# Kernel optimization log

Measured on AMD Instinct MI355X. Metric: run time of the kernel, lower is better.

## Reference

```python
"""Hybrid chunk-causal streaming encoder: one inference step for two request groups that share weights.

Layer pattern (DEPTH = 4): even layers run mixers A (chunked gMLP spatial gating, 8 heads) and
B (multi-scale trailing pooling, 4 channel groups) as parallel head groups behind one combined
input projection and one output projection. Odd layers run C (Conformer convolution module) and
D (short gated width-3 convolution) the same way. Every layer is followed by a squared-ReLU MLP.
Pre-RMSNorm before each sub-layer, plain residual adds, final RMSNorm.

Inputs:
  x_prompt      (BATCH, SEQ, D_MODEL)          first SEQ frames of BATCH new streams (positions 0..SEQ-1)
  x_sample      (DEC_BATCH, DEC_SEQ, D_MODEL)  next frames of running streams (positions PAST_LEN..)
  state_pool    (N_EVEN, DEC_BATCH, 15, B_WIDTH)  last 15 pooling-input rows per even layer
  state_conv_c  (N_ODD, DEC_BATCH, 30, C_WIDTH)   last 30 GLU-output rows (width-31 conv) per odd layer
  state_conv_d  (N_ODD, DEC_BATCH, 2, D_WIDTH)    last 2 gated rows (width-3 conv) per odd layer
  followed by all weights.

Output tuple:
  y_prompt        (BATCH, SEQ, D_MODEL)
  y_sample        (DEC_BATCH, DEC_SEQ, D_MODEL)
  new_pool_p      (N_EVEN, BATCH, 15, B_WIDTH)
  new_conv_c_p    (N_ODD, BATCH, 30, C_WIDTH)
  new_conv_d_p    (N_ODD, BATCH, 2, D_WIDTH)
  new_a_v_s       (N_EVEN, DEC_BATCH, DEC_SEQ, A_WIDTH)  normalised v rows of the new 128-block
  new_pool_s      (N_EVEN, DEC_BATCH, 15, B_WIDTH)
  new_conv_c_s    (N_ODD, DEC_BATCH, 30, C_WIDTH)
  new_conv_d_s    (N_ODD, DEC_BATCH, 2, D_WIDTH)
"""
import jax, jax.numpy as jnp
from jax import lax

D_MODEL = 1024
BATCH = 2
SEQ = 8192
DEPTH = 4
DEC_BATCH = 32
DEC_SEQ = 64
PAST_LEN = 4096

CHUNK = 64
N_EVEN = DEPTH - DEPTH // 2
N_ODD = DEPTH // 2
A_HEADS = 8
A_HEAD_DIM = D_MODEL // 16
A_WIDTH = A_HEADS * A_HEAD_DIM
A_BLOCK = 128
POOL_WINDOWS = (2, 4, 8, 16)
B_GROUPS = len(POOL_WINDOWS)
B_GROUP_DIM = D_MODEL // 8
B_WIDTH = B_GROUPS * B_GROUP_DIM
POOL_HIST = max(POOL_WINDOWS) - 1
C_WIDTH = D_MODEL // 2
C_KERNEL = 31
D_WIDTH = D_MODEL // 2
D_KERNEL = 3
EVEN_IN = 2 * A_WIDTH + B_WIDTH
ODD_IN = 2 * C_WIDTH + 3 * D_WIDTH
MIX_WIDTH = A_WIDTH + B_WIDTH
D_FF = 4 * D_MODEL
EPS = 1e-6


def rms_norm(x, g):
    xf = x.astype(jnp.float32)
    y = xf * lax.rsqrt(jnp.mean(xf * xf, axis=-1, keepdims=True) + EPS)
    return (y * g.astype(jnp.float32)).astype(x.dtype)


def layer_norm(x, g, b):
    xf = x.astype(jnp.float32)
    mu = jnp.mean(xf, axis=-1, keepdims=True)
    xc = xf - mu
    y = xc * lax.rsqrt(jnp.mean(xc * xc, axis=-1, keepdims=True) + EPS)
    return (y * g.astype(jnp.float32) + b.astype(jnp.float32)).astype(x.dtype)


def causal_dwconv(x_ext, w):
    c = w.shape[1]
    return lax.conv_general_dilated(
        x_ext, w[:, None, :].astype(x_ext.dtype), window_strides=(1,), padding="VALID",
        dimension_numbers=("NWC", "WIO", "NWC"), feature_group_count=c)


def chunk_gating(u, v, w_s, b_s):
    n, t = v.shape[0], v.shape[1]
    nb = -(-t // A_BLOCK)
    pad = nb * A_BLOCK - t
    vp = jnp.pad(v, ((0, 0), (0, pad), (0, 0), (0, 0))).reshape(n, nb, A_BLOCK, A_HEADS, A_HEAD_DIM)
    cidx = jnp.arange(A_BLOCK) // CHUNK
    mask = (cidx[None, :] <= cidx[:, None]).astype(w_s.dtype)
    mixed = jnp.einsum("hij,nbjhc->nbihc", w_s * mask[None], vp)
    mixed = mixed + b_s.T[None, None, :, :, None]
    mixed = mixed.reshape(n, nb * A_BLOCK, A_HEADS, A_HEAD_DIM)[:, :t]
    return u * mixed


def multiscale_pool(xb_ext, pos0):
    n, te, _ = xb_ext.shape
    t = te - POOL_HIST
    xf = xb_ext.astype(jnp.float32)
    csum = jnp.concatenate([jnp.zeros((n, 1, B_WIDTH), jnp.float32), jnp.cumsum(xf, axis=1)], axis=1)
    pos = pos0 + jnp.arange(t)
    outs = []
    for g, w in enumerate(POOL_WINDOWS):
        cg = csum[..., g * B_GROUP_DIM:(g + 1) * B_GROUP_DIM]
        end = cg[:, POOL_HIST + 1:POOL_HIST + 1 + t]
        start = cg[:, POOL_HIST + 1 - w:POOL_HIST + 1 - w + t]
        cnt = jnp.minimum(w, pos + 1).astype(jnp.float32)[None, :, None]
        outs.append((end - start) / cnt)
    return jnp.concatenate(outs, axis=-1) - xf[:, POOL_HIST:]


def even_mixer(h, pos0, hist_pool, w_in, w_out, a_w_s, a_b_s, a_ln_g, a_ln_b, b_pool_w, b_scale):
    n, t, _ = h.shape
    z = h @ w_in
    a = jax.nn.gelu(z[..., :2 * A_WIDTH])
    u = a[..., :A_WIDTH]
    v = layer_norm(a[..., A_WIDTH:], a_ln_g, a_ln_b)
    ya = chunk_gating(u.reshape(n, t, A_HEADS, A_HEAD_DIM), v.reshape(n, t, A_HEADS, A_HEAD_DIM),
                      a_w_s, a_b_s).reshape(n, t, A_WIDTH)
    xb_ext = jnp.concatenate([hist_pool.astype(z.dtype), z[..., 2 * A_WIDTH:]], axis=1)
    pooled = multiscale_pool(xb_ext, pos0).astype(h.dtype).reshape(n, t, B_GROUPS, B_GROUP_DIM)
    yb = jnp.einsum("ntgc,gcd->ntgd", pooled, b_pool_w).reshape(n, t, B_WIDTH) * b_scale
    y = jnp.concatenate([ya, yb], axis=-1) @ w_out
    return y, v, xb_ext[:, -POOL_HIST:]


def odd_mixer(h, hist_c, hist_d, w_in, w_out, c_conv_w, c_conv_b, c_ln_g, c_ln_b, d_conv_w):
    z = h @ w_in
    c_in = z[..., :C_WIDTH] * jax.nn.sigmoid(z[..., C_WIDTH:2 * C_WIDTH])
    c_ext = jnp.concatenate([hist_c.astype(z.dtype), c_in], axis=1)
    c = causal_dwconv(c_ext, c_conv_w) + c_conv_b
    c = jax.nn.silu(layer_norm(c, c_ln_g, c_ln_b))
    o = 2 * C_WIDTH
    gate_b = z[..., o:o + D_WIDTH]
    gate_c = z[..., o + D_WIDTH:o + 2 * D_WIDTH]
    xt = z[..., o + 2 * D_WIDTH:]
    d_ext = jnp.concatenate([hist_d.astype(z.dtype), gate_c * xt], axis=1)
    d = gate_b * causal_dwconv(d_ext, d_conv_w)
    y = jnp.concatenate([c, d], axis=-1) @ w_out
    return y, c_ext[:, -(C_KERNEL - 1):], d_ext[:, -(D_KERNEL - 1):]


def trunk(x, pos0, hist_pool, hist_c, hist_d, norm_mix_g, norm_ffn_g, final_norm_g,
          w_in_even, w_out_even, a_w_s, a_b_s, a_ln_g, a_ln_b, b_pool_w, b_scale,
          w_in_odd, w_out_odd, c_conv_w, c_conv_b, c_ln_g, c_ln_b, d_conv_w, w_ff1, w_ff2):
    vs, pools, cs, ds = [], [], [], []
    for layer in range(DEPTH):
        i = layer // 2
        h = rms_norm(x, norm_mix_g[layer])
        if layer % 2 == 0:
            y, v_rows, pool_rows = even_mixer(h, pos0, hist_pool[i], w_in_even[i], w_out_even[i],
                                              a_w_s[i], a_b_s[i], a_ln_g[i], a_ln_b[i],
                                              b_pool_w[i], b_scale[i])
            vs.append(v_rows)
            pools.append(pool_rows)
        else:
            y, c_rows, d_rows = odd_mixer(h, hist_c[i], hist_d[i], w_in_odd[i], w_out_odd[i],
                                          c_conv_w[i], c_conv_b[i], c_ln_g[i], c_ln_b[i], d_conv_w[i])
            cs.append(c_rows)
            ds.append(d_rows)
        x = x + y
        h = rms_norm(x, norm_ffn_g[layer])
        x = x + jnp.square(jax.nn.relu(h @ w_ff1[layer])) @ w_ff2[layer]
    return rms_norm(x, final_norm_g), jnp.stack(vs), jnp.stack(pools), jnp.stack(cs), jnp.stack(ds)


def setup_inputs(seed: int = 0) -> dict:
    key = jax.random.key(seed)
    ks = jax.random.split(key, 32)
    f32 = jnp.float32

    def nrm(k, shape, scale):
        return jax.random.normal(k, shape, f32) * scale

    return {
        "x_prompt": nrm(ks[0], (BATCH, SEQ, D_MODEL), 1.0),
        "x_sample": nrm(ks[1], (DEC_BATCH, DEC_SEQ, D_MODEL), 1.0),
        "state_pool": nrm(ks[2], (N_EVEN, DEC_BATCH, POOL_HIST, B_WIDTH), 1.0),
        "state_conv_c": nrm(ks[3], (N_ODD, DEC_BATCH, C_KERNEL - 1, C_WIDTH), 0.5),
        "state_conv_d": nrm(ks[4], (N_ODD, DEC_BATCH, D_KERNEL - 1, D_WIDTH), 1.0),
        "norm_mix_g": 1.0 + nrm(ks[5], (DEPTH, D_MODEL), 0.05),
        "norm_ffn_g": 1.0 + nrm(ks[6], (DEPTH, D_MODEL), 0.05),
        "final_norm_g": 1.0 + nrm(ks[7], (D_MODEL,), 0.05),
        "w_in_even": nrm(ks[8], (N_EVEN, D_MODEL, EVEN_IN), D_MODEL ** -0.5),
        "w_out_even": nrm(ks[9], (N_EVEN, MIX_WIDTH, D_MODEL), 0.5 * MIX_WIDTH ** -0.5),
        "a_w_s": nrm(ks[10], (N_EVEN, A_HEADS, A_BLOCK, A_BLOCK), A_BLOCK ** -0.5),
        "a_b_s": 1.0 + nrm(ks[11], (N_EVEN, A_HEADS, A_BLOCK), 0.05),
        "a_ln_g": 1.0 + nrm(ks[12], (N_EVEN, A_WIDTH), 0.05),
        "a_ln_b": nrm(ks[13], (N_EVEN, A_WIDTH), 0.02),
        "b_pool_w": nrm(ks[14], (N_EVEN, B_GROUPS, B_GROUP_DIM, B_GROUP_DIM), B_GROUP_DIM ** -0.5),
        "b_scale": 1.0 + nrm(ks[15], (N_EVEN, B_WIDTH), 0.1),
        "w_in_odd": nrm(ks[16], (N_ODD, D_MODEL, ODD_IN), D_MODEL ** -0.5),
        "w_out_odd": nrm(ks[17], (N_ODD, MIX_WIDTH, D_MODEL), 0.5 * MIX_WIDTH ** -0.5),
        "c_conv_w": nrm(ks[18], (N_ODD, C_KERNEL, C_WIDTH), C_KERNEL ** -0.5),
        "c_conv_b": nrm(ks[19], (N_ODD, C_WIDTH), 0.02),
        "c_ln_g": 1.0 + nrm(ks[20], (N_ODD, C_WIDTH), 0.05),
        "c_ln_b": nrm(ks[21], (N_ODD, C_WIDTH), 0.02),
        "d_conv_w": nrm(ks[22], (N_ODD, D_KERNEL, D_WIDTH), D_KERNEL ** -0.5),
        "w_ff1": nrm(ks[23], (DEPTH, D_MODEL, D_FF), D_MODEL ** -0.5),
        "w_ff2": nrm(ks[24], (DEPTH, D_FF, D_MODEL), 0.5 * D_FF ** -0.5),
    }


def reference(x_prompt, x_sample, state_pool, state_conv_c, state_conv_d,
              norm_mix_g, norm_ffn_g, final_norm_g,
              w_in_even, w_out_even, a_w_s, a_b_s, a_ln_g, a_ln_b, b_pool_w, b_scale,
              w_in_odd, w_out_odd, c_conv_w, c_conv_b, c_ln_g, c_ln_b, d_conv_w, w_ff1, w_ff2):
    nb = x_prompt.shape[0]
    dt = x_prompt.dtype
    zero_pool = jnp.zeros((N_EVEN, nb, POOL_HIST, B_WIDTH), dt)
    zero_c = jnp.zeros((N_ODD, nb, C_KERNEL - 1, C_WIDTH), dt)
    zero_d = jnp.zeros((N_ODD, nb, D_KERNEL - 1, D_WIDTH), dt)
    y_prompt, _, new_pool_p, new_conv_c_p, new_conv_d_p = trunk(
        x_prompt, 0, zero_pool, zero_c, zero_d, norm_mix_g, norm_ffn_g, final_norm_g,
        w_in_even, w_out_even, a_w_s, a_b_s, a_ln_g, a_ln_b, b_pool_w, b_scale,
        w_in_odd, w_out_odd, c_conv_w, c_conv_b, c_ln_g, c_ln_b, d_conv_w, w_ff1, w_ff2)
    y_sample, new_a_v_s, new_pool_s, new_conv_c_s, new_conv_d_s = trunk(
        x_sample, PAST_LEN, state_pool, state_conv_c, state_conv_d, norm_mix_g, norm_ffn_g, final_norm_g,
        w_in_even, w_out_even, a_w_s, a_b_s, a_ln_g, a_ln_b, b_pool_w, b_scale,
        w_in_odd, w_out_odd, c_conv_w, c_conv_b, c_ln_g, c_ln_b, d_conv_w, w_ff1, w_ff2)
    return (y_prompt, y_sample, new_pool_p, new_conv_c_p, new_conv_d_p,
            new_a_v_s, new_pool_s, new_conv_c_s, new_conv_d_s)
```

## Files before the change

kernel.hip:

```cpp
#include <hip/hip_runtime.h>
#include <hip/hip_cooperative_groups.h>
#include <cstdio>
#include <cstdint>
#ifndef PROBE_SYNC2
#define PROBE_SYNC2 0
#define PROBE_MIX2 0
#define PROBE_CVT2 0
#define PROBE_FF1X2 0
#define PROBE_IN2 0
#define PROBE_OUT2 0
#define PROBE_FF2X2 0
#endif
namespace pg8 {
#define PG8_LAS __attribute__((address_space(3)))
typedef unsigned short bf16_t;
typedef short bf16x8 __attribute__((ext_vector_type(8)));
typedef float f32x4 __attribute__((ext_vector_type(4)));
typedef unsigned u32x4 __attribute__((ext_vector_type(4)));
constexpr int BM = 256, BK = 64, HALF = 128, HTB = HALF * BK * 2  , STAGE_BYTES = 8 * HTB, NXCD = 8, WGM = 8;

__host__ __device__ __forceinline__ int lds_byte(int r, int c) { const int st = (r >> 4) * 2 + (c >> 5), rr = r & 15, cc = c & 31, ob = rr * 64 + cc * 2; return st * 1024 + (ob ^ (((ob >> 9) & 1) << 5)); }
__host__ __device__ __forceinline__ void stage_rc(int b, int& R, int& C) { const int st = b / 1024, sb = b % 1024, swz = sb ^ (((sb >> 9) & 1) << 5); R = (st >> 1) * 16 + swz / 64; C = (st & 1) * 32 + (swz % 64) / 2; }
__host__ __device__ __forceinline__ int perm32(int rho) { const int n = rho >> 4, i = rho & 15; return 8 * (i >> 2) + 4 * n + (i & 3); }

struct Unit { int pm, pn, kt0, nkt, split; };
struct Gemm { const bf16_t* A; const bf16_t* Bt; int M, N, K; };

template <int NN> struct StaticOrderT {
    static constexpr int nM = 72, nN = NN, nwg = nM * nN, nkt_unused = 0;
    int G, c, nkt;
    __host__ __device__ void init(int K, int G_, int c_) { G = G_; c = c_; nkt = K / BK; }
    __host__ __device__ static void tile_of(int L, Unit& u) {
        static_assert(nwg % NXCD == 0 && nM % WGM == 0, "order constants");
        const int q = nwg / NXCD, xcd = L % NXCD, off = L / NXCD, wgid = xcd * q + off;
        const int nig = WGM * nN, gid = wgid / nig, fm = gid * WGM;
        u.pm = fm + ((wgid % nig) % WGM); u.pn = (wgid % nig) / WGM; }
    __host__ __device__ bool next(int i, Unit& u) const {
        const int L = i * G + c; if (L >= nwg) return false;
        tile_of(L, u); u.kt0 = 0; u.nkt = nkt; u.split = -1; return true;
    }
    __device__ __forceinline__ void a_ready(const Unit&) const {}
    __device__ __forceinline__ void done(const Unit&) const {}
};
constexpr int NS = 4;
struct TailOrder256 : StaticOrderT<4> {
    __host__ __device__ bool next(int i, Unit& u) const {
        const bool has_tail = c < 32 * NS, tail_now = has_tail && i == 0, full_now = has_tail ? (i == 1) : (i == 0);
        if (!(tail_now || full_now)) return false;
        tile_of(tail_now ? 256 + c / NS : c, u);
        u.nkt = tail_now ? nkt / NS : nkt; u.split = tail_now ? c % NS : -1; u.kt0 = tail_now ? (c % NS) * (nkt / NS) : 0;
        return true;
    }
};
__device__ __forceinline__ unsigned cvt_pk_bf16(float lo, float hi) { unsigned r; asm volatile("v_cvt_pk_bf16_f32 %0, %1, %2" : "=v"(r) : "v"(lo), "v"(hi)); return r; }
typedef float f32x2 __attribute__((ext_vector_type(2)));
constexpr float NORM_EPS = 1e-6f;
constexpr size_t EPI_WS_XB = (size_t)26 << 20, EPI_WS_SS = (size_t)206 << 20, EPI_WS_PART = (size_t)218 << 20, EPI_WS_CNT = (size_t)250 << 20;
typedef float f32x2e __attribute__((ext_vector_type(2)));
__device__ __forceinline__ float gelu_tanh(float v) {
    const float z = v * (1.0f + 0.044715f * v * v) * (-1.5957691216f * 1.4426950409f);
    return v * __builtin_amdgcn_rcpf(1.0f + __builtin_amdgcn_exp2f(z));
}
__device__ __forceinline__ float sigm(float g) { return __builtin_amdgcn_rcpf(1.0f + __builtin_amdgcn_exp2f(g * -1.4426950409f)); }
__device__ __forceinline__ float row_rstd(const float* ss, int row, int fq) {
    const f32x4 sp = *(const f32x4*)(ss + (size_t)row * 16 + fq * 4); float sr = (sp[0] + sp[1]) + (sp[2] + sp[3]); sr += __shfl_xor(sr, 16); sr += __shfl_xor(sr, 32);
    return __builtin_amdgcn_rsqf(sr * (1.0f / 1024.0f) + NORM_EPS);
}
__device__ __forceinline__ void row_rstd8(const float* ss, int row0, int fq, float (&rs)[2][4]) {
    f32x4 sp[2][4];
#pragma unroll
    for (int ai = 0; ai < 2; ++ai)
#pragma unroll
        for (int m = 0; m < 4; ++m) sp[ai][m] = *(const f32x4*)(ss + (size_t)(row0 + ai * HALF + m * 16) * 16 + fq * 4);
    asm volatile("" ::: "memory");
#pragma unroll
    for (int ai = 0; ai < 2; ++ai)
#pragma unroll
        for (int m = 0; m < 4; ++m) { float sr = (sp[ai][m][0] + sp[ai][m][1]) + (sp[ai][m][2] + sp[ai][m][3]); sr += __shfl_xor(sr, 16); sr += __shfl_xor(sr, 32);
            rs[ai][m] = __builtin_amdgcn_rsqf(sr * (1.0f / 1024.0f) + NORM_EPS); }
}
template <int MODE> struct EpiAct {
    static constexpr bool PERM = true, AFTER_DRAIN = false;
    bf16_t* O; int ldc; const float* ss; float* vst;
    __device__ __forceinline__ void operator()(f32x4 (&acc)[2][2][4][2], const Unit& u, int wr, int wc, int fr_, int fq_, int wid, int lane_) const {
        int fr = fr_, fq = fq_, lane = lane_; asm volatile("" : "+v"(fr), "+v"(fq), "+v"(lane));
        const int row0 = u.pm * BM + wr * 64 + fr, col0 = u.pn * BM + wc * 32 + 8 * fq;
        const bool act = (MODE == 0) && (u.pn < 4); const bool st = (MODE == 0) && (u.pn == 2 || u.pn == 3);
        float rsv[2][4]; row_rstd8(ss, row0, fq, rsv);
#pragma unroll
        for (int ai = 0; ai < 2; ++ai)
#pragma unroll
            for (int m = 0; m < 4; ++m) { const int row = row0 + ai * HALF + m * 16; const float rs = rsv[ai][m];
                bf16_t* rowp = O + (size_t)row * ldc + col0; float s1 = 0.f, s2 = 0.f;
#pragma unroll
                for (int bj = 0; bj < 2; ++bj) { f32x4 v0 = acc[ai][bj][m][0] * rs, v1 = acc[ai][bj][m][1] * rs;
                    if (MODE == 0) { if (act) {
#pragma unroll
                        for (int e = 0; e < 4; ++e) { v0[e] = gelu_tanh(v0[e]); v1[e] = gelu_tanh(v1[e]); } }
                        if (st) { s1 += (v0[0] + v0[1]) + (v0[2] + v0[3]) + (v1[0] + v1[1]) + (v1[2] + v1[3]);
                                  s2 += (v0[0] * v0[0] + v0[1] * v0[1]) + (v0[2] * v0[2] + v0[3] * v0[3]) + (v1[0] * v1[0] + v1[1] * v1[1]) + (v1[2] * v1[2] + v1[3] * v1[3]); } }
                    if (MODE == 2) {
#pragma unroll
                        for (int e = 0; e < 4; ++e) { const float a = fmaxf(v0[e], 0.f), b = fmaxf(v1[e], 0.f); v0[e] = a * a; v1[e] = b * b; } }
                    u32x4 w; w.x = cvt_pk_bf16(v0[0], v0[1]); w.y = cvt_pk_bf16(v0[2], v0[3]); w.z = cvt_pk_bf16(v1[0], v1[1]); w.w = cvt_pk_bf16(v1[2], v1[3]);
                    *(u32x4*)(rowp + bj * HALF) = w; }
                if (MODE == 0) { if (st) { s1 += __shfl_xor(s1, 16); s1 += __shfl_xor(s1, 32); s2 += __shfl_xor(s2, 16); s2 += __shfl_xor(s2, 32);
                    if (fq == 0) *(f32x2e*)(vst + (size_t)row * 16 + ((u.pn - 2) * 4 + wc) * 2) = (f32x2e){s1, s2}; } } }
    }
};
struct EpiOdd {
    static constexpr bool PERM = true, AFTER_DRAIN = false;
    bf16_t* O; const float* ss;
    __device__ __forceinline__ void operator()(f32x4 (&acc)[2][2][4][2], const Unit& u, int wr, int wc, int fr_, int fq_, int wid, int lane_) const {
        int fr = fr_, fq = fq_, lane = lane_; asm volatile("" : "+v"(fr), "+v"(fq), "+v"(lane));
        const int row0 = u.pm * BM + wr * 64 + fr, cin = wc * 32 + 8 * fq;
        const int mode = u.pn < 4 ? 0 : (u.pn < 8 ? 1 : 2);
        const int cbase = mode == 0 ? 128 * u.pn : (mode == 1 ? 1024 + 128 * (u.pn - 4) : 512 + 256 * (u.pn - 8));
        float rsv[2][4]; row_rstd8(ss, row0, fq, rsv);
#pragma unroll
        for (int ai = 0; ai < 2; ++ai)
#pragma unroll
            for (int m = 0; m < 4; ++m) { const int row = row0 + ai * HALF + m * 16; const float rs = rsv[ai][m];
                bf16_t* rowp = O + (size_t)row * 1536 + cbase + cin;
                f32x4 a0 = acc[ai][0][m][0] * rs, a1 = acc[ai][0][m][1] * rs, b0 = acc[ai][1][m][0] * rs, b1 = acc[ai][1][m][1] * rs;
                if (mode == 2) {
                    u32x4 w; w.x = cvt_pk_bf16(a0[0], a0[1]); w.y = cvt_pk_bf16(a0[2], a0[3]); w.z = cvt_pk_bf16(a1[0], a1[1]); w.w = cvt_pk_bf16(a1[2], a1[3]); *(u32x4*)rowp = w;
                    u32x4 x; x.x = cvt_pk_bf16(b0[0], b0[1]); x.y = cvt_pk_bf16(b0[2], b0[3]); x.z = cvt_pk_bf16(b1[0], b1[1]); x.w = cvt_pk_bf16(b1[2], b1[3]); *(u32x4*)(rowp + HALF) = x;
                } else {
                    if (mode == 0) {
#pragma unroll
                        for (int e = 0; e < 4; ++e) { b0[e] = sigm(b0[e]); b1[e] = sigm(b1[e]); } }
                    a0 = a0 * b0; a1 = a1 * b1;
                    u32x4 w; w.x = cvt_pk_bf16(a0[0], a0[1]); w.y = cvt_pk_bf16(a0[2], a0[3]); w.z = cvt_pk_bf16(a1[0], a1[1]); w.w = cvt_pk_bf16(a1[2], a1[3]); *(u32x4*)rowp = w;
                } }
    }
};
struct EpiRes {
    static constexpr bool PERM = true, AFTER_DRAIN = false;
    float* X; unsigned char* wsb; int use;
#if PROBE_OUT2 || PROBE_FF2X2
    int dry;
#endif
    __device__ __forceinline__ void operator()(f32x4 (&acc)[2][2][4][2], const Unit& u, int wr, int wc, int fr_, int fq_, int wid, int lane_) const {
        int fr = fr_, fq = fq_, lane = lane_; asm volatile("" : "+v"(fr), "+v"(fq), "+v"(lane));
#if PROBE_OUT2 || PROBE_FF2X2
        if (dry) return;
#endif
        if (u.split >= 0) {
            typedef unsigned long long u64;
            const int s = u.split, tt = (int)blockIdx.x / NS; float* part = (float*)(wsb + EPI_WS_PART); unsigned* cnt = (unsigned*)(wsb + EPI_WS_CNT) + use * 256 + tt * 8 + wid;
            u64* P = (u64*)(part + (((size_t)tt * NS + s) * 8 + wid) * 8192) + lane * 2;
#pragma unroll
            for (int q = 0; q < 4; ++q)
#pragma unroll
                for (int mm = 0; mm < 2; ++mm)
#pragma unroll
                    for (int bj = 0; bj < 2; ++bj)
#pragma unroll
                        for (int n = 0; n < 2; ++n) { const f32x4 v = acc[q >> 1][bj][2 * (q & 1) + mm][n]; u64* p = P + (q * 8 + (mm * 2 + bj) * 2 + n) * 128;
                            __hip_atomic_store(p, ((u64)__float_as_uint(v[1]) << 32) | __float_as_uint(v[0]), __ATOMIC_RELAXED, __HIP_MEMORY_SCOPE_AGENT);
                            __hip_atomic_store(p + 1, ((u64)__float_as_uint(v[3]) << 32) | __float_as_uint(v[2]), __ATOMIC_RELAXED, __HIP_MEMORY_SCOPE_AGENT); }
            asm volatile("s_waitcnt vmcnt(0)" ::: "memory");
            if (lane == 0) (void)__hip_atomic_fetch_add(cnt, 1u, __ATOMIC_RELAXED, __HIP_MEMORY_SCOPE_AGENT);
            return;
        }
        const int row0 = u.pm * BM + wr * 64 + fr, col0 = u.pn * BM + wc * 32 + 8 * fq;
        bf16_t* XB = (bf16_t*)(wsb + EPI_WS_XB); float* ssout = (float*)(wsb + EPI_WS_SS) + (size_t)(use + 1) * (18432 * 16);
        const float* xsrc = X - (u.pm < 64 ? 0 : (size_t)16384 * 1024) * 0;
        if (use == 0) { typedef const float* const __attribute__((address_space(4)))* KP; const KP ka = (KP)__builtin_amdgcn_kernarg_segment_ptr(); xsrc = (u.pm < 64) ? ka[0] : ka[1] - (size_t)16384 * 1024; }
#pragma unroll
        for (int ai = 0; ai < 2; ++ai)
#pragma unroll
            for (int m = 0; m < 4; ++m) { const int row = row0 + ai * HALF + m * 16; float sq = 0.f;
                float* xp = X + (size_t)row * 1024 + col0; bf16_t* bp = XB + (size_t)row * 1024 + col0;
                const float* sp_ = xsrc + (size_t)row * 1024 + col0;
#pragma unroll
                for (int bj = 0; bj < 2; ++bj) { const f32x4 x0 = *(const f32x4*)(sp_ + bj * HALF) + acc[ai][bj][m][0], x1 = *(const f32x4*)(sp_ + bj * HALF + 4) + acc[ai][bj][m][1];
                    *(f32x4*)(xp + bj * HALF) = x0; *(f32x4*)(xp + bj * HALF + 4) = x1;
                    sq += (x0[0] * x0[0] + x0[1] * x0[1]) + (x0[2] * x0[2] + x0[3] * x0[3]) + (x1[0] * x1[0] + x1[1] * x1[1]) + (x1[2] * x1[2] + x1[3] * x1[3]);
                    u32x4 w; w.x = cvt_pk_bf16(x0[0], x0[1]); w.y = cvt_pk_bf16(x0[2], x0[3]); w.z = cvt_pk_bf16(x1[0], x1[1]); w.w = cvt_pk_bf16(x1[2], x1[3]);
                    if (use != 7) *(u32x4*)(bp + bj * HALF) = w; }
                sq += __shfl_xor(sq, 16); sq += __shfl_xor(sq, 32);
                if (fq == 0) ssout[(size_t)row * 16 + u.pn * 4 + wc] = sq;
                if (m == 3) asm volatile("" ::: "memory"); }
    }
};
__device__ __forceinline__ void tail_job(float* X, unsigned char* wsb, int use, int job, int lane) {
    typedef unsigned long long u64;
    const int tt = job >> 5, w = (job >> 2) & 7, s = job & 3, wr = w >> 2, wc = w & 3, fr = lane & 15, fq = lane >> 4;
    float* part = (float*)(wsb + EPI_WS_PART); unsigned* cnt = (unsigned*)(wsb + EPI_WS_CNT) + use * 256 + tt * 8 + w;
    { unsigned spins = 0;
      while ((unsigned)__builtin_amdgcn_readfirstlane((int)__hip_atomic_load(cnt, __ATOMIC_RELAXED, __HIP_MEMORY_SCOPE_AGENT)) < (unsigned)NS) { __builtin_amdgcn_s_sleep(2); if (++spins > (1u << 22)) break; } }
    f32x4 v[2][2][2];
#pragma unroll
    for (int mm = 0; mm < 2; ++mm)
#pragma unroll
        for (int bj = 0; bj < 2; ++bj)
#pragma unroll
            for (int n = 0; n < 2; ++n) { f32x4 sum = (f32x4){0.f, 0.f, 0.f, 0.f};
#pragma unroll
                for (int sp = 0; sp < NS; ++sp) { const u64* qp = (const u64*)(part + (((size_t)tt * NS + sp) * 8 + w) * 8192) + lane * 2 + (s * 8 + (mm * 2 + bj) * 2 + n) * 128;
                    const u64 lo = __hip_atomic_load(qp, __ATOMIC_RELAXED, __HIP_MEMORY_SCOPE_AGENT), hi = __hip_atomic_load(qp + 1, __ATOMIC_RELAXED, __HIP_MEMORY_SCOPE_AGENT);
                    sum += (f32x4){__uint_as_float((unsigned)lo), __uint_as_float((unsigned)(lo >> 32)), __uint_as_float((unsigned)hi), __uint_as_float((unsigned)(hi >> 32))}; }
                v[mm][bj][n] = sum; }
    Unit u; StaticOrderT<4>::tile_of(256 + tt, u);
    const int ai = s >> 1, row0 = u.pm * BM + ai * HALF + wr * 64 + fr, col0 = u.pn * BM + wc * 32 + 8 * fq;
    bf16_t* XB = (bf16_t*)(wsb + EPI_WS_XB); float* ssout = (float*)(wsb + EPI_WS_SS) + (size_t)(use + 1) * (18432 * 16);
    const float* xsrc = X;
    if (use == 0) { typedef const float* const __attribute__((address_space(4)))* KP; const KP ka = (KP)__builtin_amdgcn_kernarg_segment_ptr(); xsrc = (u.pm < 64) ? ka[0] : ka[1] - (size_t)16384 * 1024; }
#pragma unroll
    for (int mm = 0; mm < 2; ++mm) { const int row = row0 + (2 * (s & 1) + mm) * 16; float sq = 0.f;
        float* xp = X + (size_t)row * 1024 + col0; bf16_t* bp = XB + (size_t)row * 1024 + col0; const float* sp_ = xsrc + (size_t)row * 1024 + col0;
#pragma unroll
        for (int bj = 0; bj < 2; ++bj) { const f32x4 x0 = *(const f32x4*)(sp_ + bj * HALF) + v[mm][bj][0], x1 = *(const f32x4*)(sp_ + bj * HALF + 4) + v[mm][bj][1];
            *(f32x4*)(xp + bj * HALF) = x0; *(f32x4*)(xp + bj * HALF + 4) = x1;
            sq += (x0[0] * x0[0] + x0[1] * x0[1]) + (x0[2] * x0[2] + x0[3] * x0[3]) + (x1[0] * x1[0] + x1[1] * x1[1]) + (x1[2] * x1[2] + x1[3] * x1[3]);
            u32x4 wv; wv.x = cvt_pk_bf16(x0[0], x0[1]); wv.y = cvt_pk_bf16(x0[2], x0[3]); wv.z = cvt_pk_bf16(x1[0], x1[1]); wv.w = cvt_pk_bf16(x1[2], x1[3]);
            if (use != 7) *(u32x4*)(bp + bj * HALF) = wv; }
        sq += __shfl_xor(sq, 16); sq += __shfl_xor(sq, 32);
        if (fq == 0) ssout[(size_t)row * 16 + u.pn * 4 + wc] = sq; }
}

template <class Epi, class Sched, bool ALIGN_EPI = false, bool SP2 = false>
__device__ __forceinline__ void gemm_phase(PG8_LAS unsigned char* lds, const Gemm g, const Sched& S, const Epi& E, const int tid_in) {
    const int tid = tid_in, wid = __builtin_amdgcn_readfirstlane(tid >> 6), lane = tid & 63, wr = wid >> 2, wc = wid & 3, fr = lane & 15, fq = lane >> 4;
    const int K = g.K;
    unsigned voffA[2], voffB[2];
#pragma unroll
    for (int i = 0; i < 2; ++i) { int R, C; stage_rc(tid * 16 + i * 8192, R, C); const int Rb = Epi::PERM ? ((R & ~31) + perm32(R & 31)) : R;
        voffA[i] = (unsigned)(R * K + C) * 2u; voffB[i] = (unsigned)(Rb * K + C) * 2u; }
    const size_t kstep = (size_t)(BK * 2);
    const size_t hstep = (size_t)HALF * K * 2;
    const size_t tstep = 2 * hstep;
    const unsigned ldsw = (unsigned)wid * 1024u;
    const int aoff = lds_byte(wr * 64 + fr, fq * 8), boff = lds_byte(wc * 32 + fr, fq * 8);
#define PG8_SA(b, h) (((b) * 2 + (h)) * HTB)
#define PG8_SB(b, h) ((4 + (b) * 2 + (h)) * HTB)
#define PG8_STAGE(bufoff, gbase, voff) do { _Pragma("unroll") for (int _i = 0; _i < 2; ++_i) \
        __builtin_amdgcn_global_load_lds((const unsigned*)((const char*)(gbase) + (voff)[_i]), (PG8_LAS unsigned*)(lds + (bufoff) + ldsw + _i * 8192), 16, 0, 0); } while (0)
#define PG8_LDA(dst, b, h) do { _Pragma("unroll") for (int m = 0; m < 4; ++m) _Pragma("unroll") for (int k = 0; k < 2; ++k) dst[m][k] = *(const PG8_LAS bf16x8*)(lds + PG8_SA(b, h) + aoff + m * 2048 + k * 1024); } while (0)
#define PG8_LDB(dst, b, h) do { _Pragma("unroll") for (int n = 0; n < 2; ++n) _Pragma("unroll") for (int k = 0; k < 2; ++k) dst[n][k] = *(const PG8_LAS bf16x8*)(lds + PG8_SB(b, h) + boff + n * 2048 + k * 1024); } while (0)
#define PG8_MMA(ai, bj, At, Bt) do { __builtin_amdgcn_s_setprio(1); _Pragma("unroll") for (int m = 0; m < 4; ++m) _Pragma("unroll") for (int n = 0; n < 2; ++n) _Pragma("unroll") for (int k = 0; k < 2; ++k) \
        acc[ai][bj][m][n] = __builtin_amdgcn_mfma_f32_16x16x32_bf16(Bt[n][k], At[m][k], acc[ai][bj][m][n], 0, 0, 0); __builtin_amdgcn_s_setprio(0); } while (0)
#define PG8_WAIT_V(n) asm volatile("s_waitcnt vmcnt(" #n ")" ::: "memory")
#define PG8_WAIT_L(n) asm volatile("s_waitcnt lgkmcnt(" #n ")" ::: "memory")
#define PG8_BAR __builtin_amdgcn_s_barrier()
#define PG8_SCHED __builtin_amdgcn_sched_barrier(0)
    Unit cur, nxt; int ui = 0;
    if (!S.next(0, cur)) return;
    f32x4 acc[2][2][4][2];
#pragma unroll
    for (int a = 0; a < 2; ++a)
#pragma unroll
        for (int b = 0; b < 2; ++b)
#pragma unroll
            for (int m = 0; m < 4; ++m)
#pragma unroll
                for (int n = 0; n < 2; ++n) acc[a][b][m][n] = (f32x4){0.f, 0.f, 0.f, 0.f};
    bf16x8 At[4][2], B0[2][2], B1[2][2];
    const char* cA = (const char*)g.A + (size_t)cur.pm * tstep + (size_t)cur.kt0 * kstep; const char* cB = (const char*)g.Bt + (size_t)cur.pn * tstep + (size_t)cur.kt0 * kstep;
    S.a_ready(cur);
    if constexpr (SP2) {
        PG8_STAGE(PG8_SB(0, 0), cB, voffB); PG8_STAGE(PG8_SB(0, 1), cB + hstep, voffB); PG8_STAGE(PG8_SA(0, 0), cA, voffA); PG8_STAGE(PG8_SA(0, 1), cA + hstep, voffA);
        if (wr == 1) PG8_BAR;
        PG8_WAIT_V(2); PG8_BAR;
        PG8_STAGE(PG8_SB(1, 0), cB + kstep, voffB); PG8_STAGE(PG8_SA(1, 0), cA + kstep, voffA); PG8_STAGE(PG8_SB(1, 1), cB + hstep + kstep, voffB);
        PG8_WAIT_V(6); PG8_BAR;
    } else {
        PG8_STAGE(PG8_SB(0, 0), cB, voffB); PG8_STAGE(PG8_SA(0, 0), cA, voffA); PG8_STAGE(PG8_SB(0, 1), cB + hstep, voffB); PG8_STAGE(PG8_SA(0, 1), cA + hstep, voffA);
        if (wr == 1) PG8_BAR;
        PG8_WAIT_V(4); PG8_BAR;
        PG8_STAGE(PG8_SB(1, 0), cB + kstep, voffB); PG8_STAGE(PG8_SA(1, 0), cA + kstep, voffA); PG8_STAGE(PG8_SB(1, 1), cB + hstep + kstep, voffB);
        PG8_WAIT_V(6); PG8_BAR;
    }
    for (;;) {
        const bool has_next = S.next(ui + 1, nxt);
        const char* nA = has_next ? (const char*)g.A + (size_t)nxt.pm * tstep + (size_t)nxt.kt0 * kstep : cA; const char* nB = has_next ? (const char*)g.Bt + (size_t)nxt.pn * tstep + (size_t)nxt.kt0 * kstep : cB;
        const int nt = cur.nkt;
        for (int t = 0; t < nt; t += 2) {
            const bool last = (t == nt - 2);
            const char* a1 = cA + (size_t)(t + 1) * kstep;
            const char* a2 = last ? nA : cA + (size_t)(t + 2) * kstep; const char* b2 = last ? nB : cB + (size_t)(t + 2) * kstep;
            const char* a3 = a2 + kstep; const char* b3 = b2 + kstep;
            if (last && has_next) S.a_ready(nxt);
            if constexpr (SP2) {
            PG8_LDB(B0, 0, 0); PG8_LDB(B1, 0, 1); PG8_SCHED; PG8_LDA(At, 0, 0); PG8_STAGE(PG8_SA(1, 1), a1 + hstep, voffA);
            PG8_WAIT_V(8); PG8_WAIT_L(0); PG8_BAR; PG8_MMA(0, 0, At, B0); PG8_MMA(0, 1, At, B1); PG8_BAR; PG8_SCHED;
            PG8_LDA(At, 0, 1); PG8_STAGE(PG8_SB(0, 0), b2, voffB); PG8_STAGE(PG8_SB(0, 1), b2 + hstep, voffB); PG8_STAGE(PG8_SA(0, 0), a2, voffA);
            PG8_WAIT_V(8); PG8_WAIT_L(0); PG8_BAR; PG8_MMA(1, 0, At, B0); PG8_MMA(1, 1, At, B1); PG8_BAR; PG8_SCHED;
            PG8_LDB(B0, 1, 0); PG8_LDB(B1, 1, 1); PG8_SCHED; PG8_LDA(At, 1, 0); PG8_STAGE(PG8_SA(0, 1), a2 + hstep, voffA);
            PG8_WAIT_V(8); PG8_WAIT_L(0); PG8_BAR; PG8_MMA(0, 0, At, B0); PG8_MMA(0, 1, At, B1); PG8_BAR; PG8_SCHED;
            PG8_LDA(At, 1, 1); PG8_STAGE(PG8_SB(1, 0), b3, voffB); PG8_STAGE(PG8_SB(1, 1), b3 + hstep, voffB); PG8_STAGE(PG8_SA(1, 0), a3, voffA);
            PG8_WAIT_V(8); PG8_WAIT_L(0); PG8_BAR; PG8_MMA(1, 0, At, B0); PG8_MMA(1, 1, At, B1); PG8_BAR; PG8_SCHED;
            } else {
            PG8_LDB(B0, 0, 0); PG8_SCHED; PG8_LDA(At, 0, 0); PG8_STAGE(PG8_SA(1, 1), a1 + hstep, voffA);
            PG8_WAIT_L(8); PG8_BAR; PG8_WAIT_L(0); PG8_MMA(0, 0, At, B0); PG8_BAR; PG8_SCHED;
            PG8_LDB(B1, 0, 1); PG8_STAGE(PG8_SB(0, 0), b2, voffB);
            PG8_BAR; PG8_WAIT_L(0); PG8_MMA(0, 1, At, B1); PG8_BAR;
            PG8_LDA(At, 0, 1); PG8_STAGE(PG8_SA(0, 0), a2, voffA);
            PG8_BAR; PG8_WAIT_L(0); PG8_MMA(1, 0, At, B0); PG8_BAR; PG8_SCHED;
            PG8_STAGE(PG8_SB(0, 1), b2 + hstep, voffB);
            PG8_WAIT_V(6); PG8_BAR; PG8_MMA(1, 1, At, B1); PG8_BAR;
            PG8_LDB(B0, 1, 0); PG8_SCHED; PG8_LDA(At, 1, 0); PG8_STAGE(PG8_SA(0, 1), a2 + hstep, voffA);
            PG8_WAIT_L(8); PG8_BAR; PG8_WAIT_L(0); PG8_MMA(0, 0, At, B0); PG8_BAR; PG8_SCHED;
            PG8_LDB(B1, 1, 1); PG8_STAGE(PG8_SB(1, 0), b3, voffB);
            PG8_BAR; PG8_WAIT_L(0); PG8_MMA(0, 1, At, B1); PG8_BAR;
            PG8_LDA(At, 1, 1); PG8_STAGE(PG8_SA(1, 0), a3, voffA);
            PG8_BAR; PG8_WAIT_L(0); PG8_MMA(1, 0, At, B0); PG8_BAR; PG8_SCHED;
            PG8_STAGE(PG8_SB(1, 1), b3 + hstep, voffB);
            PG8_WAIT_V(6); PG8_BAR; PG8_MMA(1, 1, At, B1); PG8_BAR;
            }
        }
        if constexpr (ALIGN_EPI) { if (wr == 0) PG8_BAR; }
        if constexpr (!Epi::AFTER_DRAIN) { E(acc, cur, wr, wc, fr, fq, wid, lane); S.done(cur); }
        if (!has_next) break;
#pragma unroll
        for (int a = 0; a < 2; ++a)
#pragma unroll
            for (int b = 0; b < 2; ++b)
#pragma unroll
                for (int m = 0; m < 4; ++m)
#pragma unroll
                    for (int n = 0; n < 2; ++n) acc[a][b][m][n] = (f32x4){0.f, 0.f, 0.f, 0.f};
        cur = nxt; cA = nA; cB = nB; ++ui;
        if constexpr (ALIGN_EPI) { if (wr == 1) PG8_BAR; }
    }
    PG8_WAIT_V(0);
    if constexpr (!ALIGN_EPI) { if (wr == 0) PG8_BAR; }
    PG8_BAR;
    if constexpr (Epi::AFTER_DRAIN) { E.fused(acc, cur, wr, wc, fr, fq, lds, wid, lane); S.done(cur); }
#undef PG8_SA
#undef PG8_SB
#undef PG8_STAGE
#undef PG8_LDA
#undef PG8_LDB
#undef PG8_MMA
#undef PG8_WAIT_V
#undef PG8_WAIT_L
#undef PG8_BAR
#undef PG8_SCHED
}
}

namespace cg = cooperative_groups;
#define GAS __attribute__((address_space(1)))
#define LAS __attribute__((address_space(3)))
typedef unsigned short bf16;
typedef unsigned v4u __attribute__((ext_vector_type(4)));
typedef unsigned v2u __attribute__((ext_vector_type(2)));
typedef float f32x4 __attribute__((ext_vector_type(4)));
typedef float f32x2 __attribute__((ext_vector_type(2)));
typedef short bf16x8 __attribute__((ext_vector_type(8)));

constexpr int NWAVES = 8, NTHR = 512;
constexpr int D = 1024, MP = 16384, MS = 2048, M = MP + MS, FF = 4096, EVEN_IN = 1536, ODD_IN = 2560, SEQ = 8192;
constexpr float EPS = 1e-6f;
constexpr int LDS_BYTES = 147456;
constexpr size_t MiB = 1u << 20;
constexpr size_t WS_SS = 206 * MiB;
constexpr size_t WS_WIN = 1 * MiB;
constexpr size_t WS_WOUT = 6 * MiB;
constexpr size_t WS_WFF1 = 10 * MiB;
constexpr size_t WS_WFF2 = 18 * MiB;
constexpr size_t WS_XB = 26 * MiB;
constexpr size_t WS_H = 62 * MiB;
constexpr size_t WS_Z = WS_H;
constexpr size_t WS_MIX = 152 * MiB;
constexpr size_t WS_PART = 218 * MiB;
constexpr size_t WS_CNT = 250 * MiB;
constexpr size_t CNT_BYTES = 8 * 256 * 4;
constexpr size_t WS_BAR = WS_CNT + CNT_BYTES;
// ... 345 lines not shown
__device__ __forceinline__ XcdBarrier xcd_barrier_post(unsigned* bar, volatile LAS unsigned* st) {
    XcdBarrier b; b.bar = bar; b.x = xb_xcc_id(); b.st = st;
    if (threadIdx.x == 0) (void)xb_add(&bar[XB_XCNT(b.x)], 1u);
    return b;
}
__device__ __forceinline__ void xcd_barrier_complete(unsigned* bar, unsigned x, unsigned& nloc, unsigned& nx) {
    const unsigned G = gridDim.x * gridDim.y * gridDim.z;
    unsigned sum, cnt, mine, sp = 0u;
    for (;;) {
        sum = 0u; cnt = 0u; mine = 0u;
#pragma unroll
        for (unsigned j = 0; j < 16; ++j) { const unsigned c = xb_ld(&bar[XB_XCNT(j)]); sum += c; cnt += (c > 0u) ? 1u : 0u; mine = (j == x) ? c : mine; }
        if (sum == G) break;
        __builtin_amdgcn_s_sleep(1);
        if ((++sp & 255u) == 0u) { if (xb_ld(&bar[XB_TMO])) break; if (sp > XB_SPIN_CAP) { atomicAdd(&bar[XB_TMO], 1u); break; } }
    }
    nloc = mine > 0u ? mine : 1u; nx = cnt > 0u ? cnt : 1u;
}

__device__ __forceinline__ void xcd_barrier(const XcdBarrier& b) {
    asm volatile("s_waitcnt vmcnt(0)" ::: "memory");
    __syncthreads();
    if (threadIdx.x == 0) {
        unsigned* bar = b.bar;
        __builtin_amdgcn_s_waitcnt(0);
        unsigned nloc = b.st[0], nx = b.st[1];
        if (nloc == 0u) { xcd_barrier_complete(bar, b.x, nloc, nx); b.st[0] = nloc; b.st[1] = nx; }
        const unsigned old = xb_add(&bar[XB_XSUB(b.x)], 1u);
        const unsigned gen = old / nloc;
        if (old + 1u == (gen + 1u) * nloc) {
            __builtin_amdgcn_fence(__ATOMIC_RELEASE, "agent");
            asm volatile("s_waitcnt vmcnt(0)" ::: "memory");
            const unsigned og = xb_add(&bar[XB_TOP], 1u);
            const unsigned tg = og / nx;
            if (og + 1u == (tg + 1u) * nx) xb_add(&bar[XB_TOPGEN], 1u);
            else XB_SPIN(xb_ld(&bar[XB_TOPGEN]) == tg, bar);
            __builtin_amdgcn_fence(__ATOMIC_ACQUIRE, "agent");
            xb_add(&bar[XB_XGEN(b.x)], 1u);
            asm volatile("s_waitcnt vmcnt(0)" ::: "memory");
        } else {
            XB_SPIN(xb_ld(&bar[XB_XGEN(b.x)]) == gen, bar);
            __builtin_amdgcn_fence(__ATOMIC_ACQUIRE, "agent");
            asm volatile("s_waitcnt vmcnt(0)" ::: "memory");
        }
    }
    __syncthreads();
}

__global__ void __launch_bounds__(NTHR, 2) fwd_megakernel(Args A_unused) {
    extern __shared__ __attribute__((aligned(16))) unsigned char lds_raw[];
    LAS unsigned char* lds = (LAS unsigned char*)lds_raw;
    cg::grid_group grid = cg::this_grid();
    const CArgs A0 = (CArgs)__builtin_amdgcn_kernarg_segment_ptr();
    const int G = gridDim.x, bx = blockIdx.x;
    volatile LAS unsigned* xst = (volatile LAS unsigned*)(lds + LDS_BYTES - 64);
    if (threadIdx.x < 2) xst[threadIdx.x] = 0u;
    __syncthreads();
    const XcdBarrier xbar = xcd_barrier_post((unsigned*)(A0->ws + WS_BAR), xst);
#define GRID_SYNC1() xcd_barrier(xbar)
#define GRID_SYNC_CG() do { asm volatile("s_waitcnt vmcnt(0) lgkmcnt(0)" ::: "memory"); grid.sync(); } while (0)
#if PROBE_SYNC2
#define GRID_SYNC() do { GRID_SYNC1(); GRID_SYNC1(); } while (0)
#else
#define GRID_SYNC() GRID_SYNC1()
#endif
#define GRID_SYNC_UNUSED() do { } while (0)
#define PHASE_BEGIN() CArgs A = A0; LAUNDER_S(A); int tid = threadIdx.x; LAUNDER_V(tid); const int lane = tid & 63, wave = __builtin_amdgcn_readfirstlane(tid >> 6); const int gw = bx * NWAVES + wave, NGW = G * NWAVES; \
    unsigned char* ws = A->ws; float* X = A->out + O_Y; float* SS = (float*)(ws + WS_SS); bf16* XB = (bf16*)(ws + WS_XB); (void)lane; (void)gw; (void)NGW; (void)X; (void)SS; (void)XB

    {
        PHASE_BEGIN();
        cvt_run(A, 2, 0, 0, 1, 0, 0, 0, 0, 0, lds, gw, NGW, wave, lane);
        for (int m0 = gw; m0 < M; m0 += 3 * NGW) {
            f32x4 v[3][4];
#pragma unroll
            for (int r = 0; r < 3; ++r) { const int m = m0 + r * NGW; if (m < M) { const float* src = (m < MP) ? (A->in[0] + (size_t)m * D) : (A->in[1] + (size_t)(m - MP) * D);
#pragma unroll
                for (int j = 0; j < 4; ++j) v[r][j] = *(const f32x4*)(src + (lane + 64 * j) * 4); } }
#pragma unroll
            for (int r = 0; r < 3; ++r) { const int m = m0 + r * NGW; if (m < M) { float s2 = 0.f;
#pragma unroll
                for (int j = 0; j < 4; ++j) { s2 += (v[r][j][0] * v[r][j][0] + v[r][j][1] * v[r][j][1]) + (v[r][j][2] * v[r][j][2] + v[r][j][3] * v[r][j][3]);
                    v2u o; o.x = pk2(v[r][j][0], v[r][j][1]); o.y = pk2(v[r][j][2], v[r][j][3]); *(v2u*)(XB + (size_t)m * D + (lane + 64 * j) * 4) = o; }
                s2 = wave_sum(s2);
                if (lane < 4) *(f32x4*)(SS + (size_t)m * 16 + lane * 4) = (f32x4){lane == 0 ? s2 : 0.f, 0.f, 0.f, 0.f}; } }
        }
    }
    GRID_SYNC_CG();

#pragma unroll 1
    for (int layer = 0; layer < 4; ++layer) {
        const int i2 = layer >> 1; const bool odd = layer & 1;
#pragma unroll 1
        for (int rep = 0; rep < 1 + PROBE_IN2; ++rep) {
        if (!odd) { PHASE_BEGIN(); pg8::Gemm g{XB, (const bf16*)(ws + WS_WIN), M, EVEN_IN, D}; pg8::StaticOrderT<6> S; S.init(D, G, bx);
            pg8::EpiAct<0> E{(bf16*)(ws + WS_Z), EVEN_IN, SS + (size_t)(2 * layer) * M * 16, (float*)(ws + WS_VST)};
            pg8::gemm_phase<pg8::EpiAct<0>, pg8::StaticOrderT<6>, true, true>(lds, g, S, E, tid); }
        else { PHASE_BEGIN(); pg8::Gemm g{XB, (const bf16*)(ws + WS_WIN), M, ODD_IN, D}; pg8::StaticOrderT<10> S; S.init(D, G, bx);
            pg8::EpiOdd E{(bf16*)(ws + WS_Z), SS + (size_t)(2 * layer) * M * 16};
            pg8::gemm_phase<pg8::EpiOdd, pg8::StaticOrderT<10>, true, true>(lds, g, S, E, tid); } }
        GRID_SYNC();
#pragma unroll 1
        for (int rep = 0; rep < 1 + PROBE_MIX2; ++rep) {
        if (!odd) { PHASE_BEGIN(); for (int q = bx; q < M / 64; q += G) even_unit(A, i2, q, lds, tid, wave, lane); }
        else { PHASE_BEGIN(); for (int q = bx; q < M / 64; q += G) odd_unit(A, i2, q, lds, tid, wave, lane); }
        __syncthreads(); }
#pragma unroll 1
        for (int rep = 0; rep < 1 + PROBE_CVT2; ++rep)
        { PHASE_BEGIN();
          const bool skew = (G == 256); const int cgw = skew ? gw - 32 * NWAVES : gw, cng = skew ? NGW - 32 * NWAVES : NGW;
          if (cgw >= 0 && layer == 0) cvt_run(A, 1, 2, 0, 0, 0, 0, 0, 0, 0, lds, cgw, cng, wave, lane); }
        GRID_SYNC();
#pragma unroll 1
        for (int rep = 0; rep < 1 + PROBE_OUT2; ++rep)
        { PHASE_BEGIN(); pg8::Gemm g{(const bf16*)(ws + WS_MIX), (const bf16*)(ws + WS_WOUT + (size_t)(layer & 1) * 2 * MiB), M, D, D}; pg8::EpiRes E{X, ws, 2 * layer};
#if PROBE_OUT2 || PROBE_FF2X2
          E.dry = rep < PROBE_OUT2;
#endif

          if (G == 256) { pg8::TailOrder256 S; S.init(D, G, bx); pg8::gemm_phase<pg8::EpiRes, pg8::TailOrder256, true, true>(lds, g, S, E, tid); }
          else { pg8::StaticOrderT<4> S; S.init(D, G, bx); pg8::gemm_phase<pg8::EpiRes, pg8::StaticOrderT<4>, true, true>(lds, g, S, E, tid); } }
        { PHASE_BEGIN();
          if (G == 256 && bx >= 128) pg8::tail_job(X, ws, 2 * layer, (bx - 128) * NWAVES + wave, lane);
          const bool skew = (G == 256); const int cgw = skew ? gw - 128 * NWAVES : gw, cng = skew ? NGW - 128 * NWAVES : NGW;
          if (cgw >= 0) { if (layer < 3) cvt_run(A, 2, 3, layer, 0, layer + 1, 0, 0, 0, 0, lds, cgw, cng, wave, lane); else cvt_run(A, 1, 3, layer, 0, 0, 0, 0, 0, 0, lds, cgw, cng, wave, lane); } }
        GRID_SYNC();
#pragma unroll 1
        for (int rep = 0; rep < 1 + PROBE_FF1X2; ++rep)
        { PHASE_BEGIN(); pg8::Gemm g{XB, (const bf16*)(ws + WS_WFF1), M, FF, D}; pg8::StaticOrderT<16> S; S.init(D, G, bx);
          pg8::EpiAct<2> E{(bf16*)(ws + WS_H), FF, SS + (size_t)(2 * layer + 1) * M * 16, nullptr};
          pg8::gemm_phase<pg8::EpiAct<2>, pg8::StaticOrderT<16>, true, true>(lds, g, S, E, tid); }
        GRID_SYNC();
#pragma unroll 1
        for (int rep = 0; rep < 1 + PROBE_FF2X2; ++rep)
        { PHASE_BEGIN(); pg8::Gemm g{(const bf16*)(ws + WS_H), (const bf16*)(ws + WS_WFF2), M, D, FF}; pg8::EpiRes E{X, ws, 2 * layer + 1};
#if PROBE_OUT2 || PROBE_FF2X2
          E.dry = rep < PROBE_FF2X2;
#endif

          if (G == 256) { pg8::TailOrder256 S; S.init(FF, G, bx); pg8::gemm_phase<pg8::EpiRes, pg8::TailOrder256, true, true>(lds, g, S, E, tid); }
          else { pg8::StaticOrderT<4> S; S.init(FF, G, bx); pg8::gemm_phase<pg8::EpiRes, pg8::StaticOrderT<4>, true, true>(lds, g, S, E, tid); } }
        { PHASE_BEGIN(); if (G == 256 && bx >= 128) pg8::tail_job(X, ws, 2 * layer + 1, (bx - 128) * NWAVES + wave, lane); }
        if (layer < 3) { PHASE_BEGIN();
          const bool skew = (G == 256); const int cgw = skew ? gw - 128 * NWAVES : gw, cng = skew ? NGW - 128 * NWAVES : NGW;
          if (cgw >= 0) cvt_run(A, 2, 1, layer + 1, 2, layer + 1, 0, 0, 0, 0, lds, cgw, cng, wave, lane); }
        GRID_SYNC();
    }
    {
        PHASE_BEGIN();
        const float* fg = A->in[7]; const float* ss = SS + (size_t)8 * M * 16;
        f32x4 gv[4];
#pragma unroll
        for (int j = 0; j < 4; ++j) gv[j] = *(const f32x4*)(fg + (lane + 64 * j) * 4);
        for (int m0 = gw; m0 < M; m0 += 3 * NGW) {
            f32x4 v[3][4]; float sp[3];
#pragma unroll
            for (int r = 0; r < 3; ++r) { const int m = m0 + r * NGW; if (m < M) { sp[r] = lane < 16 ? ss[(size_t)m * 16 + lane] : 0.f;
#pragma unroll
                for (int j = 0; j < 4; ++j) v[r][j] = *(const f32x4*)(X + (size_t)m * D + (lane + 64 * j) * 4); } }
#pragma unroll
            for (int r = 0; r < 3; ++r) { const int m = m0 + r * NGW; if (m < M) { const float rs = __builtin_amdgcn_rsqf(wave_sum(sp[r]) * (1.0f / 1024.0f) + EPS);
#pragma unroll
                for (int j = 0; j < 4; ++j) *(f32x4*)(X + (size_t)m * D + (lane + 64 * j) * 4) = v[r][j] * rs * gv[j]; } }
        }
    }
}

extern "C" void kernel_launch(void* const* d_in, const int* in_sizes, int n_in, void* d_out, int out_size, void* d_ws, size_t ws_size, hipStream_t stream) {
    static int grid = 0;
    if (grid == 0) {
        if (n_in != 25 || (size_t)out_size != O_END || ws_size < WS_END) { fprintf(stderr, "kernel_launch: unexpected shapes (n_in %d out %d ws %zu)\n", n_in, out_size, ws_size); grid = -1; return; }
        int dev = 0, cus = 0, per_cu = 0;
        (void)hipGetDevice(&dev); (void)hipDeviceGetAttribute(&cus, hipDeviceAttributeMultiprocessorCount, dev);
        (void)hipFuncSetAttribute((const void*)fwd_megakernel, hipFuncAttributeMaxDynamicSharedMemorySize, LDS_BYTES);
        (void)hipOccupancyMaxActiveBlocksPerMultiprocessor(&per_cu, (const void*)fwd_megakernel, NTHR, LDS_BYTES);
        (void)hipGetLastError();
        if (per_cu < 1) per_cu = 1;
        grid = cus * per_cu;
        fprintf(stderr, "kernel_launch: cus %d per_cu %d grid %d ws %zu\n", cus, per_cu, grid, ws_size);
    }
    if (grid < 0) return;
    (void)hipMemsetAsync((unsigned char*)d_ws + WS_CNT, 0, ZERO_BYTES, stream);
    Args a{};
    for (int i = 0; i < 25; ++i) a.in[i] = (const float*)d_in[i];
    a.out = (float*)d_out; a.ws = (unsigned char*)d_ws;
    void* args[] = {&a};
    hipError_t e = hipLaunchCooperativeKernel((const void*)fwd_megakernel, dim3(grid), dim3(NTHR), args, LDS_BYTES, stream);
    if (e != hipSuccess) fprintf(stderr, "cooperative launch failed: %s (grid %d)\n", hipGetErrorString(e), grid);
}
```

Measured before the change: 2.325 ms.

## Store fp32 residual stream as bf16 hi/lo pair instead of fp32

The residual epilogues stop writing the fp32 residual X. They now store the existing bf16 copy (hi) plus a bf16 remainder (lo) placed in the unused upper half of each X row. Later residual reads rebuild fp32 from hi+lo, and the final RMSNorm reads the pair and then writes fp32. This removes a separate fp32 residual store and cuts residual read traffic per layer, at the cost of slightly lower precision (about 16 mantissa bits) and a changed layout for X's scratch use.

Result: no change. 2.285 ms (-1.7%).

```diff
diff --git a/kernel.hip b/kernel.hip
--- a/kernel.hip
+++ b/kernel.hip
@@ -135,6 +135,19 @@
                 } }
     }
 };
+__device__ __forceinline__ float bfl(unsigned w) { return __uint_as_float(w << 16); }
+__device__ __forceinline__ float bfh(unsigned w) { return __uint_as_float(w & 0xffff0000u); }
+__device__ __forceinline__ void res_load(int use, const float* src, const bf16_t* hp, const bf16_t* lp, f32x4& x0, f32x4& x1) {
+    if (use == 0) { x0 = *(const f32x4*)src; x1 = *(const f32x4*)(src + 4); }
+    else { const u32x4 h = *(const u32x4*)hp, l = *(const u32x4*)lp;
+        x0 = (f32x4){bfl(h.x) + bfl(l.x), bfh(h.x) + bfh(l.x), bfl(h.y) + bfl(l.y), bfh(h.y) + bfh(l.y)};
+        x1 = (f32x4){bfl(h.z) + bfl(l.z), bfh(h.z) + bfh(l.z), bfl(h.w) + bfl(l.w), bfh(h.w) + bfh(l.w)}; }
+}
+__device__ __forceinline__ void res_store(bf16_t* hp, bf16_t* lp, const f32x4 x0, const f32x4 x1) {
+    u32x4 h; h.x = cvt_pk_bf16(x0[0], x0[1]); h.y = cvt_pk_bf16(x0[2], x0[3]); h.z = cvt_pk_bf16(x1[0], x1[1]); h.w = cvt_pk_bf16(x1[2], x1[3]);
+    u32x4 l; l.x = cvt_pk_bf16(x0[0] - bfl(h.x), x0[1] - bfh(h.x)); l.y = cvt_pk_bf16(x0[2] - bfl(h.y), x0[3] - bfh(h.y)); l.z = cvt_pk_bf16(x1[0] - bfl(h.z), x1[1] - bfh(h.z)); l.w = cvt_pk_bf16(x1[2] - bfl(h.w), x1[3] - bfh(h.w));
+    *(u32x4*)hp = h; *(u32x4*)lp = l;
+}
 struct EpiRes {
     static constexpr bool PERM = true, AFTER_DRAIN = false;
     float* X; unsigned char* wsb; int use;
@@ -172,14 +185,13 @@
         for (int ai = 0; ai < 2; ++ai)
 #pragma unroll
             for (int m = 0; m < 4; ++m) { const int row = row0 + ai * HALF + m * 16; float sq = 0.f;
-                float* xp = X + (size_t)row * 1024 + col0; bf16_t* bp = XB + (size_t)row * 1024 + col0;
+                bf16_t* bp = XB + (size_t)row * 1024 + col0; bf16_t* lp = (bf16_t*)X + (size_t)row * 2048 + 1024 + col0;
                 const float* sp_ = xsrc + (size_t)row * 1024 + col0;
 #pragma unroll
-                for (int bj = 0; bj < 2; ++bj) { const f32x4 x0 = *(const f32x4*)(sp_ + bj * HALF) + acc[ai][bj][m][0], x1 = *(const f32x4*)(sp_ + bj * HALF + 4) + acc[ai][bj][m][1];
-                    *(f32x4*)(xp + bj * HALF) = x0; *(f32x4*)(xp + bj * HALF + 4) = x1;
+                for (int bj = 0; bj < 2; ++bj) { f32x4 x0, x1; res_load(use, sp_ + bj * HALF, bp + bj * HALF, lp + bj * HALF, x0, x1);
+                    x0 += acc[ai][bj][m][0]; x1 += acc[ai][bj][m][1];
                     sq += (x0[0] * x0[0] + x0[1] * x0[1]) + (x0[2] * x0[2] + x0[3] * x0[3]) + (x1[0] * x1[0] + x1[1] * x1[1]) + (x1[2] * x1[2] + x1[3] * x1[3]);
-                    u32x4 w; w.x = cvt_pk_bf16(x0[0], x0[1]); w.y = cvt_pk_bf16(x0[2], x0[3]); w.z = cvt_pk_bf16(x1[0], x1[1]); w.w = cvt_pk_bf16(x1[2], x1[3]);
-                    if (use != 7) *(u32x4*)(bp + bj * HALF) = w; }
+                    res_store(bp + bj * HALF, lp + bj * HALF, x0, x1); }
                 sq += __shfl_xor(sq, 16); sq += __shfl_xor(sq, 32);
                 if (fq == 0) ssout[(size_t)row * 16 + u.pn * 4 + wc] = sq;
                 if (m == 3) asm volatile("" ::: "memory"); }
@@ -210,13 +222,12 @@
     if (use == 0) { typedef const float* const __attribute__((address_space(4)))* KP; const KP ka = (KP)__builtin_amdgcn_kernarg_segment_ptr(); xsrc = (u.pm < 64) ? ka[0] : ka[1] - (size_t)16384 * 1024; }
 #pragma unroll
     for (int mm = 0; mm < 2; ++mm) { const int row = row0 + (2 * (s & 1) + mm) * 16; float sq = 0.f;
-        float* xp = X + (size_t)row * 1024 + col0; bf16_t* bp = XB + (size_t)row * 1024 + col0; const float* sp_ = xsrc + (size_t)row * 1024 + col0;
-#pragma unroll
-        for (int bj = 0; bj < 2; ++bj) { const f32x4 x0 = *(const f32x4*)(sp_ + bj * HALF) + v[mm][bj][0], x1 = *(const f32x4*)(sp_ + bj * HALF + 4) + v[mm][bj][1];
-            *(f32x4*)(xp + bj * HALF) = x0; *(f32x4*)(xp + bj * HALF + 4) = x1;
+        bf16_t* bp = XB + (size_t)row * 1024 + col0; bf16_t* lp = (bf16_t*)X + (size_t)row * 2048 + 1024 + col0; const float* sp_ = xsrc + (size_t)row * 1024 + col0;
+#pragma unroll
+        for (int bj = 0; bj < 2; ++bj) { f32x4 x0, x1; res_load(use, sp_ + bj * HALF, bp + bj * HALF, lp + bj * HALF, x0, x1);
+            x0 += v[mm][bj][0]; x1 += v[mm][bj][1];
             sq += (x0[0] * x0[0] + x0[1] * x0[1]) + (x0[2] * x0[2] + x0[3] * x0[3]) + (x1[0] * x1[0] + x1[1] * x1[1]) + (x1[2] * x1[2] + x1[3] * x1[3]);
-            u32x4 wv; wv.x = cvt_pk_bf16(x0[0], x0[1]); wv.y = cvt_pk_bf16(x0[2], x0[3]); wv.z = cvt_pk_bf16(x1[0], x1[1]); wv.w = cvt_pk_bf16(x1[2], x1[3]);
-            if (use != 7) *(u32x4*)(bp + bj * HALF) = wv; }
+            res_store(bp + bj * HALF, lp + bj * HALF, x0, x1); }
         sq += __shfl_xor(sq, 16); sq += __shfl_xor(sq, 32);
         if (fq == 0) ssout[(size_t)row * 16 + u.pn * 4 + wc] = sq; }
 }
@@ -868,16 +879,17 @@
         f32x4 gv[4];
 #pragma unroll
         for (int j = 0; j < 4; ++j) gv[j] = *(const f32x4*)(fg + (lane + 64 * j) * 4);
-        for (int m0 = gw; m0 < M; m0 += 3 * NGW) {
-            f32x4 v[3][4]; float sp[3];
-#pragma unroll
-            for (int r = 0; r < 3; ++r) { const int m = m0 + r * NGW; if (m < M) { sp[r] = lane < 16 ? ss[(size_t)m * 16 + lane] : 0.f;
-#pragma unroll
-                for (int j = 0; j < 4; ++j) v[r][j] = *(const f32x4*)(X + (size_t)m * D + (lane + 64 * j) * 4); } }
-#pragma unroll
-            for (int r = 0; r < 3; ++r) { const int m = m0 + r * NGW; if (m < M) { const float rs = __builtin_amdgcn_rsqf(wave_sum(sp[r]) * (1.0f / 1024.0f) + EPS);
-#pragma unroll
-                for (int j = 0; j < 4; ++j) *(f32x4*)(X + (size_t)m * D + (lane + 64 * j) * 4) = v[r][j] * rs * gv[j]; } }
+        const bf16* XL = (const bf16*)X;
+        for (int m = gw; m < M; m += NGW) {
+            const float spv = lane < 16 ? ss[(size_t)m * 16 + lane] : 0.f;
+            v2u h[4], l[4];
+#pragma unroll
+            for (int j = 0; j < 4; ++j) { h[j] = *(const v2u*)(XB + (size_t)m * D + (lane + 64 * j) * 4); l[j] = *(const v2u*)(XL + (size_t)m * 2048 + 1024 + (lane + 64 * j) * 4); }
+            const float rs = __builtin_amdgcn_rsqf(wave_sum(spv) * (1.0f / 1024.0f) + EPS);
+            asm volatile("s_waitcnt vmcnt(0)" ::: "memory");
+#pragma unroll
+            for (int j = 0; j < 4; ++j) { const f32x4 x = (f32x4){bflo(h[j].x) + bflo(l[j].x), bfhi(h[j].x) + bfhi(l[j].x), bflo(h[j].y) + bflo(l[j].y), bfhi(h[j].y) + bfhi(l[j].y)};
+                *(f32x4*)(X + (size_t)m * D + (lane + 64 * j) * 4) = x * rs * gv[j]; }
         }
     }
 }
```
